# Performance work log

Hardware: AMD Instinct MI355X
Metric: run time of the kernel (lower is better)

The kernel has to match this reference:

```python
"""Hybrid decoder trunk: DEPTH layers of a Griffin-style gated parallel mixer block
(LongNet dilated sliding-window attention + HGRN2 gated linear recurrence), wrapped
in a Conformer-style macaron pair of half-step SwiGLU FFNs, with a per-layer
cross-attention sub-layer into a fixed memory, and a final RMSNorm.

Inputs:
  x          (BATCH, SEQ, D_MODEL) float32   residual stream
  mem        (BATCH, N_MEM, D_MODEL) float32 memory tokens
  positions  (BATCH, SEQ) int32              token positions for rotary
  weights    stacked over layers with a leading DEPTH axis
Output:
  (BATCH, SEQ, D_MODEL) float32
"""
import jax, jax.numpy as jnp
from jax import lax

D_MODEL = 1024
BATCH = 4
SEQ = 4096
DEPTH = 2

N_MEM = 256
ATT_GROUPS = ((128, 1), (512, 4), (2048, 16))
N_ATT_GROUPS = len(ATT_GROUPS)
ATT_HEADS = 4
ATT_HEAD_DIM = 128
ATT_WIDTH = ATT_HEADS * ATT_HEAD_DIM
Q_BLOCK = 128
HGRN_EXPAND = 128
HGRN_WIDTH = D_MODEL
HGRN_HEADS = HGRN_WIDTH // HGRN_EXPAND
HGRN_CHUNK = 64
D_FF = 2816
X_HEADS = 4
X_HEAD_DIM = D_MODEL // X_HEADS
ROPE_THETA = 10000.0
EPS = 1e-6
IN_SIZES = (N_ATT_GROUPS * ATT_WIDTH,) * 3 + (HGRN_WIDTH,) * 4 + (D_MODEL,) * 2
N_IN = sum(IN_SIZES)


def rms_norm(x, g):
    xf = x.astype(jnp.float32)
    y = xf * lax.rsqrt(jnp.mean(xf * xf, axis=-1, keepdims=True) + EPS)
    return (y * g.astype(jnp.float32)).astype(x.dtype)


def swiglu(h, w_gu, w_down):
    gate, up = jnp.split(h @ w_gu, 2, axis=-1)
    return (jax.nn.silu(gate) * up) @ w_down


def rope_tables(positions, dim, dtype):
    inv_freq = ROPE_THETA ** (-jnp.arange(0, dim, 2, dtype=jnp.float32) / dim)
    ang = positions.astype(jnp.float32)[..., None] * inv_freq
    cos = jnp.cos(ang)[:, :, None, None, :].astype(dtype)
    sin = jnp.sin(ang)[:, :, None, None, :].astype(dtype)
    return cos, sin


def apply_rope(x, cos, sin):
    x1, x2 = jnp.split(x, 2, axis=-1)
    return jnp.concatenate([x1 * cos - x2 * sin, x2 * cos + x1 * sin], axis=-1)


def dilated_attention(q, k, v):
    """Causal LongNet-style mixture of dilations.
    q,k,v: (B,T,G,H,dh). Group g query at t attends keys t - j*d_g, j=0..window_g/d_g
    (gathered by stride). Head slot h of all groups is merged by weighting each group's
    output with its softmax denominator (i.e. a joint softmax over the union of keys).
    Returns (B,T,H*dh)."""
    B, T, G, H, dh = q.shape
    n_blk = T // Q_BLOCK
    scale = dh ** -0.5
    k_groups = [k[:, :, gi] for gi in range(G)]
    v_groups = [v[:, :, gi] for gi in range(G)]

    def block(b):
        t0 = b * Q_BLOCK
        tq = t0 + jnp.arange(Q_BLOCK)
        q_blk = lax.dynamic_slice_in_dim(q, t0, Q_BLOCK, axis=1)
        outs, lses = [], []
        for gi, (window, dil) in enumerate(ATT_GROUPS):
            j = jnp.arange(window // dil + 1)
            idx = tq[:, None] - dil * j[None, :]
            valid = idx >= 0
            idx = jnp.maximum(idx, 0)
            k_sel = k_groups[gi][:, idx]
            v_sel = v_groups[gi][:, idx]
            s = jnp.einsum('bqhd,bqjhd->bqhj', q_blk[:, :, gi], k_sel,
                           preferred_element_type=jnp.float32) * scale
            s = jnp.where(valid[None, :, None, :], s, -jnp.inf)
            m = jnp.max(s, axis=-1, keepdims=True)
            p = jnp.exp(s - m)
            den = jnp.sum(p, axis=-1)
            o = jnp.einsum('bqhj,bqjhd->bqhd', p, v_sel.astype(jnp.float32)) / den[..., None]
            outs.append(o)
            lses.append(m[..., 0] + jnp.log(den))
        w = jax.nn.softmax(jnp.stack(lses, axis=-1), axis=-1)
        o = jnp.einsum('bqhgd,bqhg->bqhd', jnp.stack(outs, axis=-2), w)
        return o.astype(q.dtype)

    o = lax.map(block, jnp.arange(n_blk))
    return o.transpose(1, 0, 2, 3, 4).reshape(B, T, H * dh)


def hgrn2_recurrence(q, f_logit, i, lb):
    """HGRN2 chunkwise: f = lb + (1-lb)*sigmoid(f_logit), S_t = diag(f_t) S_{t-1} + (1-f_t) i_t^T,
    o_t = S_t^T q_t. q,f_logit,i: (B,T,H,N); lb: (H*N,). Returns (B,T,H,N) float32."""
    B, T, H, N = q.shape
    C = HGRN_CHUNK
    NC = T // C
    lb = lb.reshape(H, N).astype(jnp.float32)
    f = lb + (1.0 - lb) * jax.nn.sigmoid(f_logit.astype(jnp.float32))
    g = jnp.log(f)
    k = 1.0 - f
    qs = q.astype(jnp.float32) * (N ** -0.5)

    def to_chunks(a):
        return a.reshape(B, NC, C, H, a.shape[-1]).transpose(1, 0, 3, 2, 4)

    causal = jnp.tril(jnp.ones((C, C), dtype=bool))

    def step(S, inp):
        qc, kc, vc, gc = inp
        b = jnp.cumsum(gc, axis=2)
        diff = b[:, :, :, None, :] - b[:, :, None, :, :]
        decay = jnp.exp(jnp.where(causal[:, :, None], diff, -jnp.inf))
        A = jnp.einsum('bhtn,bhsn,bhtsn->bhts', qc, kc, decay)
        o = (jnp.einsum('bhts,bhsv->bhtv', A, vc)
             + jnp.einsum('bhtn,bhnv->bhtv', qc * jnp.exp(b), S))
        b_last = b[:, :, -1:, :]
        S = (jnp.exp(b_last[:, :, 0, :])[..., None] * S
             + jnp.einsum('bhsn,bhsv->bhnv', kc * jnp.exp(b_last - b), vc))
        return S, o

    S0 = jnp.zeros((B, H, N, i.shape[-1]), jnp.float32)
    _, o = lax.scan(step, S0, (to_chunks(qs), to_chunks(k),
                               to_chunks(i.astype(jnp.float32)), to_chunks(g)))
    return o.transpose(1, 0, 3, 2, 4).reshape(B, T, H, -1)


def cross_attention(h, mem_n, wq, wkv, wo):
    B, T, _ = h.shape
    M = mem_n.shape[1]
    q = (h @ wq).reshape(B, T, X_HEADS, X_HEAD_DIM)
    k, v = jnp.split(mem_n @ wkv, 2, axis=-1)
    k = k.reshape(B, M, X_HEADS, X_HEAD_DIM)
    v = v.reshape(B, M, X_HEADS, X_HEAD_DIM)
    s = jnp.einsum('bthd,bmhd->bhtm', q, k, preferred_element_type=jnp.float32) * (X_HEAD_DIM ** -0.5)
    p = jax.nn.softmax(s, axis=-1)
    o = jnp.einsum('bhtm,bmhd->bthd', p, v.astype(jnp.float32)).astype(h.dtype)
    return o.reshape(B, T, X_HEADS * X_HEAD_DIM) @ wo


def setup_inputs(seed: int = 0) -> dict:
    key = jax.random.key(seed)
    ks = iter(jax.random.split(key, 32))
    f32 = jnp.float32

    def w(shape, fan_in):
        return jax.random.normal(next(ks), shape, f32) * (fan_in ** -0.5)

    def gain(shape):
        return 1.0 + 0.02 * jax.random.normal(next(ks), shape, f32)

    L = DEPTH
    return {
        "x": jax.random.normal(next(ks), (BATCH, SEQ, D_MODEL), f32),
        "mem": jax.random.normal(next(ks), (BATCH, N_MEM, D_MODEL), f32),
        "positions": jnp.broadcast_to(jnp.arange(SEQ, dtype=jnp.int32), (BATCH, SEQ)),
        "ffn1_norm": gain((L, D_MODEL)),
        "ffn1_w_gu": w((L, D_MODEL, 2 * D_FF), D_MODEL),
        "ffn1_w_down": w((L, D_FF, D_MODEL), D_FF),
        "mix_norm": gain((L, D_MODEL)),
        "w_in": w((L, D_MODEL, N_IN), D_MODEL),
        "hgrn_lower_bounds": 0.1 * jax.random.normal(next(ks), (L, HGRN_WIDTH), f32),
        "hgrn_head_norm": gain((L, HGRN_WIDTH)),
        "w_att_branch": w((L, ATT_WIDTH, D_MODEL), ATT_WIDTH),
        "w_hgrn_branch": w((L, HGRN_WIDTH, D_MODEL), HGRN_WIDTH),
        "w_mix_out": w((L, D_MODEL, D_MODEL), D_MODEL),
        "xattn_norm": gain((L, D_MODEL)),
        "mem_norm": gain((L, D_MODEL)),
        "xattn_wq": w((L, D_MODEL, X_HEADS * X_HEAD_DIM), D_MODEL),
        "xattn_wkv": w((L, D_MODEL, 2 * X_HEADS * X_HEAD_DIM), D_MODEL),
        "xattn_wo": w((L, X_HEADS * X_HEAD_DIM, D_MODEL), X_HEADS * X_HEAD_DIM),
        "ffn2_norm": gain((L, D_MODEL)),
        "ffn2_w_gu": w((L, D_MODEL, 2 * D_FF), D_MODEL),
        "ffn2_w_down": w((L, D_FF, D_MODEL), D_FF),
        "final_norm": gain((D_MODEL,)),
    }


def reference(x, mem, positions, ffn1_norm, ffn1_w_gu, ffn1_w_down, mix_norm, w_in,
              hgrn_lower_bounds, hgrn_head_norm, w_att_branch, w_hgrn_branch, w_mix_out,
              xattn_norm, mem_norm, xattn_wq, xattn_wkv, xattn_wo,
              ffn2_norm, ffn2_w_gu, ffn2_w_down, final_norm):
    B, T, _ = x.shape
    cos, sin = rope_tables(positions, ATT_HEAD_DIM, x.dtype)
    lb_p = jax.nn.softmax(hgrn_lower_bounds.astype(jnp.float32), axis=0)
    lb_all = jnp.cumsum(lb_p, axis=0) - lb_p[0]
    split_at = [sum(IN_SIZES[:n]) for n in range(1, len(IN_SIZES))]

    for l in range(DEPTH):
        x = x + 0.5 * swiglu(rms_norm(x, ffn1_norm[l]), ffn1_w_gu[l], ffn1_w_down[l])

        h = rms_norm(x, mix_norm[l])
        z = h @ w_in[l]
        q_a, k_a, v_a, q_b, f_b, i_b, og_b, gate_a, gate_b = jnp.split(z, split_at, axis=-1)
        att_shape = (B, T, N_ATT_GROUPS, ATT_HEADS, ATT_HEAD_DIM)
        q_a = apply_rope(q_a.reshape(att_shape), cos, sin)
        k_a = apply_rope(k_a.reshape(att_shape), cos, sin)
        v_a = v_a.reshape(att_shape)
        y_a = dilated_attention(q_a, k_a, v_a) @ w_att_branch[l]

        hg_shape = (B, T, HGRN_HEADS, HGRN_EXPAND)
        o_b = hgrn2_recurrence(q_b.reshape(hg_shape), f_b.reshape(hg_shape),
                               i_b.reshape(hg_shape), lb_all[l])
        o_b = rms_norm(o_b, hgrn_head_norm[l].reshape(HGRN_HEADS, HGRN_EXPAND))
        o_b = o_b.reshape(B, T, HGRN_WIDTH).astype(x.dtype) * jax.nn.silu(og_b)
        y_b = o_b @ w_hgrn_branch[l]

        merged = jax.nn.sigmoid(gate_a) * y_a + jax.nn.sigmoid(gate_b) * y_b
        x = x + merged @ w_mix_out[l]

        x = x + cross_attention(rms_norm(x, xattn_norm[l]), rms_norm(mem, mem_norm[l]),
                                xattn_wq[l], xattn_wkv[l], xattn_wo[l])

        x = x + 0.5 * swiglu(rms_norm(x, ffn2_norm[l]), ffn2_w_gu[l], ffn2_w_down[l])

    return rms_norm(x, final_norm)
```

## Files before the change

### kernel.hip

```cpp
#include <hip/hip_runtime.h>
#include <hip/hip_cooperative_groups.h>
#include <cstdio>
#include <cstdint>
namespace cg = cooperative_groups;
namespace pg8 {
#define PG8_LAS __attribute__((address_space(3)))
typedef unsigned short bf16_t;
typedef short bf16x8 __attribute__((ext_vector_type(8)));
typedef float f32x4 __attribute__((ext_vector_type(4)));
typedef unsigned u32x4 __attribute__((ext_vector_type(4)));
constexpr int BM = 256, BK = 64, HALF = 128, HTB = HALF * BK * 2  , STAGE_BYTES = 8 * HTB, NXCD = 8, WGM = 8;

__host__ __device__ __forceinline__ int lds_byte(int r, int c) { const int st = (r >> 4) * 2 + (c >> 5), rr = r & 15, cc = c & 31, ob = rr * 64 + cc * 2; return st * 1024 + (ob ^ (((ob >> 9) & 1) << 5)); }
__host__ __device__ __forceinline__ void stage_rc(int b, int& R, int& C) { const int st = b / 1024, sb = b % 1024, swz = sb ^ (((sb >> 9) & 1) << 5); R = (st >> 1) * 16 + swz / 64; C = (st & 1) * 32 + (swz % 64) / 2; }
__host__ __device__ __forceinline__ int perm32(int rho) { const int n = rho >> 4, i = rho & 15; return 8 * (i >> 2) + 4 * n + (i & 3); }

struct Unit { int pm, pn; };
struct Gemm { const bf16_t* A; const bf16_t* Bt; int M, N, K, lda, ldb; };

struct StaticOrder {
    int nM, nN, nwg, G, c;
    __host__ __device__ void init(int M, int N, int G_, int c_) { nM = M / BM; nN = N / BM; nwg = nM * nN; G = G_; c = c_; }
    __host__ __device__ bool next(int i, Unit& u) const {
        const long L = (long)i * G + c; if (L >= nwg) return false;
// ... 379 lines not shown
            u32x4 o1 = (u32x4){0u, 0u, 0u, 0u}, o2 = o1;
            if (uu >= 0) { const size_t tok = (size_t)(tokbase + (uu << dsh)); const bf16* kp = Z + tok * NATT + colk + 8 * pc;
                rope8(*(const u32x4*)kp, *(const u32x4*)(kp + 64), cosT + tok * 64 + 8 * pc, sinT + tok * 64 + 8 * pc, o1, o2); }
            *(LAS u32x4*)(KL + kk * KSTR + 16 * pc) = o1; *(LAS u32x4*)(KL + kk * KSTR + 128 + 16 * pc) = o2;
        }
#pragma unroll
        for (int i = 0; i < 8; ++i) {
            const int p = tid + 512 * i, kk = p >> 4, cb = p & 15, uu = u0 - 128 + kk;
            u32x4 x = (u32x4){0u, 0u, 0u, 0u};
            if (uu >= 0) x = *(const u32x4*)(Z + (size_t)(tokbase + (uu << dsh)) * NATT + colv + 8 * cb);
            const unsigned base = (unsigned)((((kk >> 2) ^ (cb & 7)) << 3) + (kk & 3) * 2);
#pragma unroll
            for (int jj = 0; jj < 8; ++jj) *(LAS unsigned short*)(VL + (8 * cb + jj) * VSTR + base) = (unsigned short)(x[jj >> 1] >> (16 * (jj & 1)));
        }
        const int qi = 16 * wid + fr; const size_t tq = (size_t)(tokbase + ((u0 + qi) << dsh));
        bf16x8 qf[4];
#pragma unroll
        for (int k2 = 0; k2 < 2; ++k2) { const int i0 = 32 * k2 + 8 * fq; const bf16* qp = Z + tq * NATT + colq + i0; u32x4 o1, o2;
            rope8(*(const u32x4*)qp, *(const u32x4*)(qp + 64), cosT + tq * 64 + i0, sinT + tq * 64 + i0, o1, o2); qf[k2] = mk8(o1); qf[k2 + 2] = mk8(o2); }
        __syncthreads();
        const int tw = wid & ~1;
        f32x4 s[10];
#pragma unroll
        for (int tix = 0; tix < 10; ++tix) { s[tix] = (f32x4){0.f, 0.f, 0.f, 0.f}; const int kt = tw + tix;
#pragma unroll
            for (int k4 = 0; k4 < 4; ++k4) { const bf16x8 av = *(const LAS bf16x8*)(KL + (16 * kt + fr) * KSTR + (32 * k4 + 8 * fq) * 2); s[tix] = MFMA16(av, qf[k4], s[tix]); } }
        const float scale = 0.08838834764831845f; float mx = -INFINITY;
#pragma unroll
        for (int tix = 0; tix < 10; ++tix)
#pragma unroll
            for (int e = 0; e < 4; ++e) { const int kk = 16 * (tw + tix) + 4 * fq + e; const bool ok = (kk >= qi) && (kk <= qi + 128) && (u0 - 128 + kk >= 0);
                const float v = ok ? s[tix][e] * scale : -INFINITY; s[tix][e] = v; mx = fmaxf(mx, v); }
        mx = fmaxf(mx, __shfl_xor(mx, 16)); mx = fmaxf(mx, __shfl_xor(mx, 32));
        float den = 0.f;
#pragma unroll
        for (int tix = 0; tix < 10; ++tix)
#pragma unroll
            for (int e = 0; e < 4; ++e) { const float p = __expf(s[tix][e] - mx); s[tix][e] = p; den += p; }
        den += __shfl_xor(den, 16); den += __shfl_xor(den, 32);
        bf16x8 pf[5];
#pragma unroll
        for (int pp = 0; pp < 5; ++pp) { u32x4 pw; pw.x = pk2(s[2 * pp][0], s[2 * pp][1]); pw.y = pk2(s[2 * pp][2], s[2 * pp][3]); pw.z = pk2(s[2 * pp + 1][0], s[2 * pp + 1][1]); pw.w = pk2(s[2 * pp + 1][2], s[2 * pp + 1][3]); pf[pp] = mk8(pw); }
        f32x4 o[8];
#pragma unroll
        for (int dt = 0; dt < 8; ++dt) { o[dt] = (f32x4){0.f, 0.f, 0.f, 0.f};
            const int dh = 16 * dt + fr, sw = (2 * dt + (fr >> 3)) & 7;
            const LAS unsigned char* va = VL + dh * VSTR + 32 * tw + ((fq ^ sw) << 3); const LAS unsigned char* vb2 = VL + dh * VSTR + 32 * tw + (((fq + 4) ^ sw) << 3);
#pragma unroll
            for (int pp = 0; pp < 5; ++pp) { const s16x4 lo = *(const LAS s16x4*)(va + 64 * pp), hi = *(const LAS s16x4*)(vb2 + 64 * pp);
                const bf16x8 vb = __builtin_shufflevector(lo, hi, 0, 1, 2, 3, 4, 5, 6, 7); o[dt] = MFMA16(pf[pp], vb, o[dt]); }
        }
        const float inv = 1.0f / den, lse = mx + __logf(den);
#pragma unroll
        for (int e = 0; e < 4; ++e) { const float iq = __shfl(inv, 4 * fq + e);
            bf16* op = OG + (size_t)(tokbase + ((u0 + 16 * wid + 4 * fq + e) << dsh)) * 1536 + colq + fr;
#pragma unroll
            for (int dt = 0; dt < 8; ++dt) op[16 * dt] = (bf16)f2bf(o[dt][e] * iq); }
        if (lane < 16) LSE[tq * 12 + g * 4 + h] = lse;
    }
}

DI void merge_phase(const bf16* OG, const float* LSE, bf16* AO, int gtid, int NGT) {
    for (int idx = gtid; idx < M * 64; idx += NGT) {
        const int tok = idx >> 6, h = (idx >> 4) & 3, c = idx & 15;
        const float l0 = LSE[(size_t)tok * 12 + h], l1 = LSE[(size_t)tok * 12 + 4 + h], l2 = LSE[(size_t)tok * 12 + 8 + h];
        const float mx = fmaxf(l0, fmaxf(l1, l2)); float w0 = __expf(l0 - mx), w1 = __expf(l1 - mx), w2 = __expf(l2 - mx); const float inv = 1.0f / (w0 + w1 + w2); w0 *= inv; w1 *= inv; w2 *= inv;
        const bf16* p = OG + (size_t)tok * 1536 + h * 128 + 8 * c;
        const u32x4 a = *(const u32x4*)p, b = *(const u32x4*)(p + 512), d = *(const u32x4*)(p + 1024); u32x4 o;
#pragma unroll
        for (int q = 0; q < 4; ++q) o[q] = pk2(w0 * lo16(a[q]) + w1 * lo16(b[q]) + w2 * lo16(d[q]), w0 * hi16(a[q]) + w1 * hi16(b[q]) + w2 * hi16(d[q]));
        *(u32x4*)(AO + (size_t)tok * 512 + h * 128 + 8 * c) = o;
    }
}

DI void xattn_stage_vt(LAS unsigned char* VL, const bf16* memVT, int b, int h, int hh, int tid) {
#pragma unroll
    for (int i = 0; i < 8; ++i) { const int p = tid + 512 * i, dhr = p >> 5, c = p & 31;
        const u32x4 x = *(const u32x4*)(memVT + (size_t)(h * 256 + 128 * hh + dhr) * MROWS + b * NMEM + 8 * c);
        u32x2 lo, hi; lo.x = x.x; lo.y = x.y; hi.x = x.z; hi.y = x.w;
        *(LAS u32x2*)(VL + vt_off(dhr, 2 * c)) = lo; *(LAS u32x2*)(VL + vt_off(dhr, 2 * c + 1)) = hi; }
}
DI void xattn_phase(LAS unsigned char* L, const bf16* Qx, const bf16* memK, const bf16* memVT, bf16* Ox, int G, int bid, int tid) {
    const int wid = __builtin_amdgcn_readfirstlane(tid >> 6), lane = tid & 63, fr = lane & 15, fq = lane >> 4;
    LAS unsigned char* KL = L; LAS unsigned char* VL = L + KL_BYTES;
    for (int unit = bid; unit < 512; unit += G) {
        const int j = unit & 31, h = (unit >> 5) & 3, b = unit >> 7;
        const int tok0 = b * T + 128 * j; const size_t tq = (size_t)(tok0 + 16 * wid + fr);
        bf16x8 qf[8];
#pragma unroll
        for (int k = 0; k < 8; ++k) qf[k] = *(const bf16x8*)(Qx + tq * D + h * 256 + 32 * k + 8 * fq);
        f32x4 s[16];
#pragma unroll
        for (int kt = 0; kt < 16; ++kt) s[kt] = (f32x4){0.f, 0.f, 0.f, 0.f};
#pragma unroll
        for (int hh = 0; hh < 2; ++hh) {
            __syncthreads();
#pragma unroll
            for (int i = 0; i < 8; ++i) { const int p = tid + 512 * i, m = p >> 4, cb = p & 15;
                *(LAS u32x4*)(KL + m * KSTR + 16 * cb) = *(const u32x4*)(memK + (size_t)(b * NMEM + m) * D + h * 256 + 128 * hh + 8 * cb); }
            if (hh == 0) xattn_stage_vt(VL, memVT, b, h, 0, tid);
            __syncthreads();
#pragma unroll
            for (int kt = 0; kt < 16; ++kt)
#pragma unroll
                for (int k4 = 0; k4 < 4; ++k4) { const bf16x8 av = *(const LAS bf16x8*)(KL + (16 * kt + fr) * KSTR + (32 * k4 + 8 * fq) * 2); s[kt] = MFMA16(av, qf[4 * hh + k4], s[kt]); }
        }
        float mx = -INFINITY;
#pragma unroll
        for (int kt = 0; kt < 16; ++kt)
#pragma unroll
            for (int e = 0; e < 4; ++e) { const float v = s[kt][e] * 0.0625f; s[kt][e] = v; mx = fmaxf(mx, v); }
        mx = fmaxf(mx, __shfl_xor(mx, 16)); mx = fmaxf(mx, __shfl_xor(mx, 32));
        float den = 0.f;
#pragma unroll
        for (int kt = 0; kt < 16; ++kt)
#pragma unroll
            for (int e = 0; e < 4; ++e) { const float p = __expf(s[kt][e] - mx); s[kt][e] = p; den += p; }
        den += __shfl_xor(den, 16); den += __shfl_xor(den, 32);
        bf16x8 pf[8];
#pragma unroll
        for (int pp = 0; pp < 8; ++pp) { u32x4 pw; pw.x = pk2(s[2 * pp][0], s[2 * pp][1]); pw.y = pk2(s[2 * pp][2], s[2 * pp][3]); pw.z = pk2(s[2 * pp + 1][0], s[2 * pp + 1][1]); pw.w = pk2(s[2 * pp + 1][2], s[2 * pp + 1][3]); pf[pp] = mk8(pw); }
        const float inv = 1.0f / den; float iq[4];
#pragma unroll
        for (int e = 0; e < 4; ++e) iq[e] = __shfl(inv, 4 * fq + e);
#pragma unroll
        for (int hh = 0; hh < 2; ++hh) {
            if (hh == 1) { __syncthreads(); xattn_stage_vt(VL, memVT, b, h, 1, tid); __syncthreads(); }
            f32x4 o[8];
#pragma unroll
            for (int dt = 0; dt < 8; ++dt) { o[dt] = (f32x4){0.f, 0.f, 0.f, 0.f};
                const int dh = 16 * dt + fr, sw = (2 * dt + (fr >> 3)) & 7;
                const LAS unsigned char* va = VL + dh * VSTR + ((fq ^ sw) << 3); const LAS unsigned char* vb2 = VL + dh * VSTR + (((fq + 4) ^ sw) << 3);
#pragma unroll
                for (int pp = 0; pp < 8; ++pp) { const s16x4 lo = *(const LAS s16x4*)(va + 64 * pp), hi = *(const LAS s16x4*)(vb2 + 64 * pp);
                    const bf16x8 vb = __builtin_shufflevector(lo, hi, 0, 1, 2, 3, 4, 5, 6, 7); o[dt] = MFMA16(pf[pp], vb, o[dt]); }
            }
#pragma unroll
            for (int e = 0; e < 4; ++e) { bf16* op = Ox + (size_t)(tok0 + 16 * wid + 4 * fq + e) * D + h * 256 + 128 * hh + fr;
#pragma unroll
                for (int dt = 0; dt < 8; ++dt) op[16 * dt] = (bf16)f2bf(o[dt][e] * iq[e]); }
        }
    }
}

constexpr int H1_QA = 0, H1_KA = 64 * 272, H1_VT = 2 * 64 * 272, H1_TOT = H1_VT + 128 * 144;
template <bool DRY> DI void hgrn1_phase(LAS unsigned char* L, bf16* Z2, const float* lbraw, int layer, float* DEC, unsigned long long* OI, int G, int bid, int tid) {
    const int wid = __builtin_amdgcn_readfirstlane(tid >> 6), lane = tid & 63, fr = lane & 15, fq = lane >> 4;
    const int n = tid & 127, rg = tid >> 7, tt = wid & 3, vh = wid >> 2;
    LAS float* TOT = (LAS float*)(L + H1_TOT);
    for (int unit = bid; unit < 2048; unit += G) {
        const int c = unit & 63, h = (unit >> 6) & 7, b = unit >> 9, tok0 = b * T + 64 * c, ch = h * 128 + n;
        float lbv = 0.f;
        if (layer > 0) { const float e0 = lbraw[ch], e1 = lbraw[D + ch]; lbv = 1.0f / (1.0f + expf(e0 - e1)); }
        float q[16], cs[16], kg[16]; unsigned short vr[16]; unsigned short ogr[16];
#pragma unroll
        for (int vi = 0; vi < 4; ++vi)
#pragma unroll
            for (int e = 0; e < 4; ++e) ogr[4 * vi + e] = Z2[(size_t)(tok0 + 16 * tt + 4 * fq + e) * NH2 + 3072 + h * 128 + 16 * (4 * vh + vi) + fr];
        bf16* base = Z2 + (size_t)(tok0 + 16 * rg) * NH2 + ch;
#pragma unroll
        for (int r = 0; r < 16; ++r) { const bf16* p = base + (size_t)r * NH2; q[r] = bf2f(p[0]); cs[r] = bf2f(p[1024]); vr[r] = p[2048]; }
        float run = 0.f;
#pragma unroll
        for (int r = 0; r < 16; ++r) { const float fl = cs[r]; const float sg = 1.0f / (1.0f + __expf(-fl)); const float f = lbv + (1.0f - lbv) * sg;
            kg[r] = (1.0f - lbv) / (1.0f + __expf(fl)); run += __logf(f); cs[r] = run; }
        asm volatile("s_waitcnt vmcnt(0)" ::: "memory");
        TOT[rg * 128 + n] = run;
        __syncthreads();
        const float t0 = TOT[n], t1 = TOT[128 + n], t2 = TOT[256 + n], t3 = TOT[384 + n];
        const float off = rg == 0 ? 0.f : (rg == 1 ? t0 : (rg == 2 ? t0 + t1 : t0 + t1 + t2));
        const float bmid = t0 + t1, blast = (t0 + t1) + (t2 + t3);
        const float qscale = 0.08838834764831845f;
        float kh[16];
#pragma unroll
        for (int r = 0; r < 16; ++r) { const float bt = off + cs[r]; const float qs = q[r] * qscale; const int row = 16 * rg + r;
            if (!DRY) base[(size_t)r * NH2] = (bf16)f2bf(qs * __expf(bt));
            *(LAS unsigned short*)(L + H1_QA + row * 272 + n * 2) = (unsigned short)f2bf(qs * __expf(bt - bmid));
            *(LAS unsigned short*)(L + H1_KA + row * 272 + n * 2) = (unsigned short)f2bf(kg[r] * __expf(bmid - bt));
            kh[r] = kg[r] * __expf(blast - bt); }
        u32x4 k0, k1, v0, v1;
#pragma unroll
        for (int qd = 0; qd < 4; ++qd) { k0[qd] = pk2(kh[2 * qd], kh[2 * qd + 1]); k1[qd] = pk2(kh[8 + 2 * qd], kh[9 + 2 * qd]);
            v0[qd] = (unsigned)vr[2 * qd] | ((unsigned)vr[2 * qd + 1] << 16); v1[qd] = (unsigned)vr[8 + 2 * qd] | ((unsigned)vr[9 + 2 * qd] << 16); }
        bf16* slot = Z2 + (size_t)(tok0 + (n >> 1)) * NH2 + h * 128 + (n & 1) * 64 + 16 * rg;
        if (!DRY) { *(u32x4*)(slot + 1024) = k0; *(u32x4*)(slot + 1024 + 8) = k1;
        *(u32x4*)(slot + 2048) = v0; *(u32x4*)(slot + 2048 + 8) = v1; }
        *(LAS u32x4*)(L + H1_VT + n * 144 + 32 * rg) = v0; *(LAS u32x4*)(L + H1_VT + n * 144 + 32 * rg + 16) = v1;
        if (!DRY && rg == 0) DEC[(size_t)unit * 128 + n] = __expf(blast);
        __syncthreads();
        bf16x8 bq[4];
#pragma unroll
        for (int k4 = 0; k4 < 4; ++k4) bq[k4] = *(const LAS bf16x8*)(L + H1_QA + (16 * tt + fr) * 272 + (32 * k4 + 8 * fq) * 2);
        f32x4 at[4];
#pragma unroll
        for (int st = 0; st < 4; ++st) { at[st] = (f32x4){0.f, 0.f, 0.f, 0.f};
            if (st <= tt) {
#pragma unroll
                for (int k4 = 0; k4 < 4; ++k4) { const bf16x8 av = *(const LAS bf16x8*)(L + H1_KA + (16 * st + fr) * 272 + (32 * k4 + 8 * fq) * 2); at[st] = MFMA16(av, bq[k4], at[st]); }
                if (st == tt) {
#pragma unroll
                    for (int e = 0; e < 4; ++e) if (4 * fq + e > fr) at[st][e] = 0.f; }
            } }
        bf16x8 pf[2];
#pragma unroll
        for (int pp = 0; pp < 2; ++pp) { u32x4 pw; pw.x = pk2(at[2 * pp][0], at[2 * pp][1]); pw.y = pk2(at[2 * pp][2], at[2 * pp][3]); pw.z = pk2(at[2 * pp + 1][0], at[2 * pp + 1][1]); pw.w = pk2(at[2 * pp + 1][2], at[2 * pp + 1][3]); pf[pp] = mk8(pw); }
#pragma unroll
        for (int vi = 0; vi < 4; ++vi) { const int vt = 4 * vh + vi; f32x4 o = (f32x4){0.f, 0.f, 0.f, 0.f};
#pragma unroll
            for (int pp = 0; pp < 2; ++pp) { const LAS unsigned char* vp = L + H1_VT + (16 * vt + fr) * 144 + (32 * pp + 4 * fq) * 2;
                const s16x4 lo = *(const LAS s16x4*)vp, hi = *(const LAS s16x4*)(vp + 32);
                const bf16x8 vb = __builtin_shufflevector(lo, hi, 0, 1, 2, 3, 4, 5, 6, 7); o = MFMA16(pf[pp], vb, o); }
            if (!DRY) OI[((size_t)(unit * 4 + tt) * 8 + vt) * 64 + lane] = (unsigned long long)pk2(o[0], o[1]) | ((unsigned long long)pk2(o[2], o[3]) << 32);
            float gsv[4];
#pragma unroll
            for (int e = 0; e < 4; ++e) { const float gv = bf2f(ogr[4 * vi + e]); gsv[e] = gv * sigmoidf_(gv); }
            const int P = (tt * 8 + vt) * 64 + lane;
            if (!DRY) *(unsigned long long*)(Z2 + (size_t)(tok0 + (P >> 5)) * NH2 + 3072 + h * 128 + (P & 31) * 4) = (unsigned long long)pk2(gsv[0], gsv[1]) | ((unsigned long long)pk2(gsv[2], gsv[3]) << 32); }
    }
}

constexpr int H2_BUF = 36352, H2_KHT = 17408, H2_DEC = 35840, H2_RS = 2 * H2_BUF;
template <bool DRY> DI void hgrn2_phase(LAS unsigned char* L, bf16* Z2, const float* DEC, const unsigned long long* OI, const float* gain, int bh, int tid) {
    const int w = __builtin_amdgcn_readfirstlane(tid >> 6), lane = tid & 63, fr = lane & 15, fq = lane >> 4;
    const int b = bh >> 3, h = bh & 7, unit0 = bh * 64, vcol = 16 * w + fr;
    const float gn = gain[h * 128 + vcol];
    LAS float* RS = (LAS float*)(L + H2_RS);
    u32x4 sq[2], sk[2]; f32x4 sd = (f32x4){0.f, 0.f, 0.f, 0.f};
#define H2_LOAD(cc) do { const int tok0_ = b * T + 64 * (cc); _Pragma("unroll") for (int i = 0; i < 2; ++i) { const int p = tid + 512 * i, row = p >> 4, cb = p & 15; \
        const bf16* rp = Z2 + (size_t)(tok0_ + row) * NH2 + h * 128 + 8 * cb; sq[i] = *(const u32x4*)rp; sk[i] = *(const u32x4*)(rp + 1024); } \
        if (tid < 32) sd = *(const f32x4*)(DEC + (size_t)(unit0 + (cc)) * 128 + 4 * tid); } while (0)
#define H2_WRITE(bi) do { LAS unsigned char* B_ = L + (bi) * H2_BUF; _Pragma("unroll") for (int i = 0; i < 2; ++i) { const int p = tid + 512 * i, row = p >> 4, cb = p & 15; \
        *(LAS u32x4*)(B_ + row * 272 + 16 * cb) = sq[i]; *(LAS u32x4*)(B_ + H2_KHT + (2 * row + (cb >> 3)) * 144 + 16 * (cb & 7)) = sk[i]; } \
        if (tid < 32) *(LAS f32x4*)(B_ + H2_DEC + 16 * tid) = sd; } while (0)
#define H2_PRIV(cc, VT_, OI_, GS_) do { const int tok0_ = b * T + 64 * (cc); \
        const bf16* vp_ = Z2 + (size_t)(tok0_ + (vcol >> 1)) * NH2 + 2048 + h * 128 + (vcol & 1) * 64 + 8 * fq; VT_[0] = *(const u32x4*)vp_; VT_[1] = *(const u32x4*)(vp_ + 32); \
        _Pragma("unroll") for (int tt_ = 0; tt_ < 4; ++tt_) { OI_[tt_] = OI[((size_t)((unit0 + (cc)) * 4 + tt_) * 8 + w) * 64 + lane]; const int P_ = (tt_ * 8 + w) * 64 + lane; \
            GS_[tt_] = *(const unsigned long long*)(Z2 + (size_t)(tok0_ + (P_ >> 5)) * NH2 + 3072 + h * 128 + (P_ & 31) * 4); } } while (0)
    u32x4 vtf[2]; unsigned long long oi[4], gs[4];
    H2_LOAD(0); H2_WRITE(0); H2_PRIV(0, vtf, oi, gs);
    if (tid < 192) RS[tid] = 0.f;
    f32x4 S[8];
#pragma unroll
    for (int nt = 0; nt < 8; ++nt) S[nt] = (f32x4){0.f, 0.f, 0.f, 0.f};
    __syncthreads();
    for (int c = 0; c < 64; ++c) {
        LAS unsigned char* Bc = L + (c & 1) * H2_BUF;
        LAS float* RSc = RS + (c % 3) * 64;
        asm volatile("" : "+v"(vtf[0]), "+v"(vtf[1]), "+v"(oi[0]), "+v"(oi[1]), "+v"(oi[2]), "+v"(oi[3]), "+v"(gs[0]), "+v"(gs[1]), "+v"(gs[2]), "+v"(gs[3]));
        u32x4 nvt[2]; unsigned long long noi[4], ngs[4];
        const int cn = c + 1 < 64 ? c + 1 : c;
        H2_LOAD(cn); H2_PRIV(cn, nvt, noi, ngs);
        bf16x8 qa[4][4];
#pragma unroll
        for (int tt = 0; tt < 4; ++tt)
#pragma unroll
            for (int np = 0; np < 4; ++np) { const LAS unsigned char* qp = Bc + (16 * tt + fr) * 272 + (32 * np + 4 * fq) * 2;
                const s16x4 lo = *(const LAS s16x4*)qp, hi = *(const LAS s16x4*)(qp + 32); qa[tt][np] = __builtin_shufflevector(lo, hi, 0, 1, 2, 3, 4, 5, 6, 7); }
        bf16x8 sb[4];
#pragma unroll
        for (int np = 0; np < 4; ++np) { u32x4 pw; pw.x = pk2(S[2 * np][0], S[2 * np][1]); pw.y = pk2(S[2 * np][2], S[2 * np][3]); pw.z = pk2(S[2 * np + 1][0], S[2 * np + 1][1]); pw.w = pk2(S[2 * np + 1][2], S[2 * np + 1][3]); sb[np] = mk8(pw); }
        f32x4 o[4];
#pragma unroll
        for (int tt = 0; tt < 4; ++tt) { const unsigned lo = (unsigned)oi[tt], hi = (unsigned)(oi[tt] >> 32); o[tt] = (f32x4){lo16(lo), hi16(lo), lo16(hi), hi16(hi)}; }
#pragma unroll
        for (int np = 0; np < 4; ++np)
#pragma unroll
            for (int tt = 0; tt < 4; ++tt) o[tt] = MFMA16(qa[tt][np], sb[np], o[tt]);
#pragma unroll
        for (int tt = 0; tt < 4; ++tt)
#pragma unroll
            for (int e = 0; e < 4; ++e) { const float q2 = row16_sum(o[tt][e] * o[tt][e]);
                if (fr == 0) __hip_atomic_fetch_add(RSc + 16 * tt + 4 * fq + e, q2, __ATOMIC_RELAXED, __HIP_MEMORY_SCOPE_WORKGROUP); }
        if (tid < 64) RS[((c + 1) % 3) * 64 + tid] = 0.f;
        LBAR();
        const int tok0 = b * T + 64 * c;
#pragma unroll
        for (int tt = 0; tt < 4; ++tt) { const f32x4 rs = *(const LAS f32x4*)(RSc + 16 * tt + 4 * fq);
            const unsigned glo = (unsigned)gs[tt], ghi = (unsigned)(gs[tt] >> 32); const float gv[4] = {lo16(glo), hi16(glo), lo16(ghi), hi16(ghi)};
#pragma unroll
            for (int e = 0; e < 4; ++e) { const float rstd = 1.0f / sqrtf(rs[e] * (1.0f / 128.0f) + EPS);
                const float ov_ = o[tt][e] * rstd * gn * gv[e];
                if (!DRY || ov_ == 12345.678f) Z2[(size_t)(tok0 + 16 * tt + 4 * fq + e) * NH2 + 3072 + h * 128 + vcol] = (bf16)f2bf(ov_); } }
        bf16x8 ka[8][2];
#pragma unroll
        for (int nt = 0; nt < 8; ++nt)
#pragma unroll
            for (int ks = 0; ks < 2; ++ks) ka[nt][ks] = *(const LAS bf16x8*)(Bc + H2_KHT + (16 * nt + fr) * 144 + (32 * ks + 8 * fq) * 2);
#pragma unroll
        for (int nt = 0; nt < 8; ++nt) { const f32x4 dv = *(const LAS f32x4*)(Bc + H2_DEC + (16 * nt + 4 * fq) * 4); S[nt] = S[nt] * dv; }
#pragma unroll
        for (int ks = 0; ks < 2; ++ks)
#pragma unroll
            for (int nt = 0; nt < 8; ++nt) S[nt] = MFMA16(ka[nt][ks], mk8(vtf[ks]), S[nt]);
        if (c + 1 < 64) H2_WRITE((c + 1) & 1);
        vtf[0] = nvt[0]; vtf[1] = nvt[1];
#pragma unroll
        for (int i = 0; i < 4; ++i) { oi[i] = noi[i]; gs[i] = ngs[i]; }
        LBAR();
    }
#undef H2_LOAD
#undef H2_WRITE
#undef H2_PRIV
}

#define XB_TMO      128
#define XB_XCNT(j)  (256  + 64 * (j))
#define XB_XSUB(j)  (1280 + 64 * (j))
#define XB_XGEN(j)  (2304 + 64 * (j))
#define XB_TOP      3328
#define XB_TOPGEN   3392
#define XCD_BAR_WORDS 3456
#define XB_SPIN_CAP (1u << 18)

__device__ __forceinline__ unsigned xb_ld(unsigned* p)              { return __hip_atomic_load(p, __ATOMIC_RELAXED, __HIP_MEMORY_SCOPE_AGENT); }
__device__ __forceinline__ unsigned xb_add(unsigned* p, unsigned v) { return __hip_atomic_fetch_add(p, v, __ATOMIC_RELAXED, __HIP_MEMORY_SCOPE_AGENT); }
__device__ __forceinline__ unsigned xb_xcc_id() { return (unsigned)__builtin_amdgcn_s_getreg((3 << 11) | 20) & 0xFu; }
#define XB_SPIN(cond, bar) do { unsigned _sp = 0; while (cond) { __builtin_amdgcn_s_sleep(1); \
    if ((++_sp & 255u) == 0u) { if (xb_ld(&(bar)[XB_TMO])) break; if (_sp > XB_SPIN_CAP) { atomicAdd(&(bar)[XB_TMO], 1u); break; } } } } while (0)

struct XcdBarrier {
    unsigned* bar; unsigned x;
    volatile LAS unsigned* st;
};

__device__ __forceinline__ XcdBarrier xcd_barrier_post(unsigned* bar, volatile LAS unsigned* st) {
    XcdBarrier b; b.bar = bar; b.x = xb_xcc_id(); b.st = st;
    if (threadIdx.x == 0) (void)xb_add(&bar[XB_XCNT(b.x)], 1u);
    return b;
}
__device__ __forceinline__ void xcd_barrier_complete(unsigned* bar, unsigned x, unsigned& nloc, unsigned& nx) {
    const unsigned G = gridDim.x * gridDim.y * gridDim.z;
    unsigned sum, cnt, mine, sp = 0u;
    for (;;) {
        sum = 0u; cnt = 0u; mine = 0u;
#pragma unroll
        for (unsigned j = 0; j < 16; ++j) { const unsigned c = xb_ld(&bar[XB_XCNT(j)]); sum += c; cnt += (c > 0u) ? 1u : 0u; mine = (j == x) ? c : mine; }
        if (sum == G) break;
        __builtin_amdgcn_s_sleep(1);
        if ((++sp & 255u) == 0u) { if (xb_ld(&bar[XB_TMO])) break; if (sp > XB_SPIN_CAP) { atomicAdd(&bar[XB_TMO], 1u); break; } }
    }
    nloc = mine > 0u ? mine : 1u; nx = cnt > 0u ? cnt : 1u;
}

__device__ __forceinline__ void xcd_barrier(const XcdBarrier& b) {
    asm volatile("s_waitcnt vmcnt(0)" ::: "memory");
    __syncthreads();
    if (threadIdx.x == 0) {
        unsigned* bar = b.bar;
        __builtin_amdgcn_s_waitcnt(0);
        unsigned nloc = b.st[0], nx = b.st[1];
        if (nloc == 0u) { xcd_barrier_complete(bar, b.x, nloc, nx); b.st[0] = nloc; b.st[1] = nx; }
        const unsigned old = xb_add(&bar[XB_XSUB(b.x)], 1u);
        const unsigned gen = old / nloc;
        if (old + 1u == (gen + 1u) * nloc) {
            __builtin_amdgcn_fence(__ATOMIC_RELEASE, "agent");
            asm volatile("s_waitcnt vmcnt(0)" ::: "memory");
            const unsigned og = xb_add(&bar[XB_TOP], 1u);
            const unsigned tg = og / nx;
            if (og + 1u == (tg + 1u) * nx) xb_add(&bar[XB_TOPGEN], 1u);
            else XB_SPIN(xb_ld(&bar[XB_TOPGEN]) == tg, bar);
            __builtin_amdgcn_fence(__ATOMIC_ACQUIRE, "agent");
            xb_add(&bar[XB_XGEN(b.x)], 1u);
            asm volatile("s_waitcnt vmcnt(0)" ::: "memory");
        } else {
            XB_SPIN(xb_ld(&bar[XB_XGEN(b.x)]) == gen, bar);
            __builtin_amdgcn_fence(__ATOMIC_ACQUIRE, "agent");
            asm volatile("s_waitcnt vmcnt(0)" ::: "memory");
        }
    }
    __syncthreads();
}

#ifndef PROBE_SYNC
#define PROBE_SYNC 0
#endif
#ifndef PROBE_ATT
#define PROBE_ATT 0
#endif
#ifndef PROBE_GEMM
#define PROBE_GEMM 0
#endif
#ifndef PROBE_HG
#define PROBE_HG 0
#endif
#ifndef PROBE_CONV
#define PROBE_CONV 0
#endif
#define GSYNC() do { xcd_barrier(xbar); if (PROBE_SYNC) xcd_barrier(xbar); } while (0)
#define REP(n) for (int rep_ = 0; rep_ < 1 + (n); ++rep_)
#define FRESH() unsigned char* ws = a.ws; asm volatile("" : "+s"(ws)); int tid = threadIdx.x; asm volatile("" : "+v"(tid)); \
    const int lane = tid & 63, wave = __builtin_amdgcn_readfirstlane(tid >> 6); int G = gridDim.x, bid = blockIdx.x; asm volatile("" : "+s"(G), "+s"(bid)); \
    const int gw = bid * 8 + wave, NGW = G * 8, gtid = bid * 512 + tid, NGT = G * 512; float* X = a.out; asm volatile("" : "+s"(X)); \
    bf16* Xb = (bf16*)(ws + WS_XB); float* ssq = (float*)(ws + WS_SSQ); bf16* Z = (bf16*)(ws + WS_Z); \
    (void)lane; (void)gw; (void)NGW; (void)gtid; (void)NGT; (void)Xb; (void)ssq; (void)Z; (void)X;

__global__ void __launch_bounds__(512, 2) fwd_megakernel(Args a) {
    extern __shared__ __attribute__((aligned(16))) unsigned char lds_raw[];
    LAS unsigned char* L = (LAS unsigned char*)lds_raw;
    volatile LAS unsigned* MISC = (volatile LAS unsigned*)(L + LDS_BYTES - 64);
    if (threadIdx.x < 16) MISC[threadIdx.x] = 0u;
    __syncthreads();
    const XcdBarrier xbar = xcd_barrier_post((unsigned*)(a.ws + WS_CTL), MISC);

    REP(PROBE_CONV) { FRESH(); conv_weights(a, 0, L, gw, NGW, wave, lane); }
    { FRESH(); prologue_misc(a, gw, NGW, lane, gtid, NGT); }
    cg::this_grid().sync();

    for (int l = 0; l < 2; ++l) {
        if (l > 0) { REP(PROBE_CONV) { FRESH(); conv_weights(a, l, L, gw, NGW, wave, lane); } GSYNC(); }
        REP(PROBE_GEMM) { FRESH(); run_gemm(L, Xb, D, (const bf16*)(ws + W_GU1), D, M, 2 * DFF, D, G, bid, EpiSwiglu{Z, ssq}); }
        GSYNC();
        { FRESH(); run_gemm(L, Z, DFF, (const bf16*)(ws + W_DN1), DFF, M, D, DFF, G, bid, EpiResid{l == 0 ? (const float*)a.in[0] : X, X, Xb, ssq, 0.5f}); }
        GSYNC();
        REP(PROBE_GEMM) { FRESH(); run_gemm(L, Xb, D, (const bf16*)(ws + W_IN), D, M, NATT, D, G, bid, EpiZ{Z, NATT, ssq}); }
        GSYNC();
        REP(PROBE_ATT) { FRESH(); dil_attn_phase(L, Z, (const float*)(ws + WS_COS), (const float*)(ws + WS_SIN), (bf16*)(ws + WS_OG), (float*)(ws + WS_LSE), G, bid, tid); }
        GSYNC();
        REP(PROBE_GEMM) { FRESH(); run_gemm(L, Xb, D, (const bf16*)(ws + W_IN) + (size_t)NATT * D, D, M, NH2, D, G, bid, EpiZ{Z, NH2, ssq}); }
        { FRESH(); merge_phase((const bf16*)(ws + WS_OG), (const float*)(ws + WS_LSE), (bf16*)(ws + WS_AO), gtid, NGT); }
        GSYNC();
#if PROBE_HG
        { FRESH(); hgrn1_phase<true>(L, Z, (const float*)a.in[8], l, (float*)(ws + WS_DEC), (unsigned long long*)(ws + WS_OG), G, bid, tid); }
#endif
        { FRESH(); hgrn1_phase<false>(L, Z, (const float*)a.in[8], l, (float*)(ws + WS_DEC), (unsigned long long*)(ws + WS_OG), G, bid, tid); }
        GSYNC();
        { FRESH();
#if PROBE_HG
          if (bid < 32) { hgrn2_phase<true>(L, Z, (const float*)(ws + WS_DEC), (const unsigned long long*)(ws + WS_OG), (const float*)a.in[9] + (size_t)l * D, bid, tid); __syncthreads(); }
#endif
          if (bid < 32) hgrn2_phase<false>(L, Z, (const float*)(ws + WS_DEC), (const unsigned long long*)(ws + WS_OG), (const float*)a.in[9] + (size_t)l * D, bid, tid);
          else {
            const bf16* memN = (const bf16*)(ws + WS_MEMN) + (size_t)l * MROWS * D; const bf16* Wkv = (const bf16*)(ws + W_KV);
            run_gemm(L, memN, D, Wkv, D, MROWS, D, D, G - 32, bid - 32, EpiZ{(bf16*)(ws + WS_MEMK), D, nullptr});
            run_gemm(L, Wkv + (size_t)D * D, D, memN, D, D, MROWS, D, G - 32, G - 1 - bid, EpiZ{(bf16*)(ws + WS_MEMVT), MROWS, nullptr});
          } }
        GSYNC();
        REP(PROBE_GEMM) { FRESH(); run_gemm(L, Xb, D, (const bf16*)(ws + W_IN) + (size_t)(NATT + NH2) * D, D, M, 2048, D, G, bid, EpiZ{Z, NH2, ssq}); }
        GSYNC();
        { FRESH(); run_gemm(L, (const bf16*)(ws + WS_AO), 512, (const bf16*)(ws + W_AB), 512, M, D, 512, G, bid, EpiGate<false>{Z, NH2, Z + 2048, NH2}); }
        { FRESH(); run_gemm(L, Z + 3072, NH2, (const bf16*)(ws + W_HB), D, M, D, D, G, bid, EpiGate<true>{Z + 1024, NH2, Z + 2048, NH2}); }
        GSYNC();
        { FRESH(); run_gemm(L, Z + 2048, NH2, (const bf16*)(ws + W_MO), D, M, D, D, G, bid, EpiResid{X, X, Xb, ssq, 1.0f}); }
        GSYNC();
        REP(PROBE_GEMM) { FRESH(); run_gemm(L, Xb, D, (const bf16*)(ws + W_Q), D, M, D, D, G, bid, EpiZ{Z, D, ssq}); }
        GSYNC();
        REP(PROBE_ATT) { FRESH(); xattn_phase(L, Z, (const bf16*)(ws + WS_MEMK), (const bf16*)(ws + WS_MEMVT), Z + (size_t)M * D, G, bid, tid); }
        GSYNC();
        { FRESH(); run_gemm(L, Z + (size_t)M * D, D, (const bf16*)(ws + W_O), D, M, D, D, G, bid, EpiResid{X, X, Xb, ssq, 1.0f}); }
        GSYNC();
        REP(PROBE_GEMM) { FRESH(); run_gemm(L, Xb, D, (const bf16*)(ws + W_GU2), D, M, 2 * DFF, D, G, bid, EpiSwiglu{Z, ssq}); }
        GSYNC();
        { FRESH(); run_gemm(L, Z, DFF, (const bf16*)(ws + W_DN2), DFF, M, D, DFF, G, bid, EpiResid{X, X, Xb, ssq, 0.5f}); }
        GSYNC();
    }
    { FRESH();
      const float* fg = (const float*)a.in[21];
      for (int m = gw; m < M; m += NGW) {
        f32x4* xr = (f32x4*)(X + (size_t)m * D) + lane; const f32x4* gr = (const f32x4*)fg + lane;
        f32x4 v[4]; float s = 0.f;
#pragma unroll
        for (int j = 0; j < 4; ++j) { v[j] = xr[64 * j]; s += (v[j][0] * v[j][0] + v[j][1] * v[j][1]) + (v[j][2] * v[j][2] + v[j][3] * v[j][3]); }
        const float rs = 1.0f / sqrtf(wave_sum(s) * (1.0f / D) + EPS);
#pragma unroll
        for (int j = 0; j < 4; ++j) xr[64 * j] = v[j] * rs * gr[64 * j];
      } }
}

extern "C" void kernel_launch(void* const* d_in, const int* in_sizes, int n_in, void* d_out, int out_size, void* d_ws, size_t ws_size, hipStream_t stream) {
    static int grid = 0;
    if (grid == 0) {
        if (n_in != 22 || out_size != M * D || ws_size < WS_END) { fprintf(stderr, "kernel_launch: unexpected shapes (n_in %d out %d ws %zu)\n", n_in, out_size, ws_size); grid = -1; return; }
        int dev = 0, cus = 0, per_cu = 0;
        hipGetDevice(&dev); hipDeviceGetAttribute(&cus, hipDeviceAttributeMultiprocessorCount, dev);
        hipFuncSetAttribute((const void*)fwd_megakernel, hipFuncAttributeMaxDynamicSharedMemorySize, LDS_BYTES);
        hipOccupancyMaxActiveBlocksPerMultiprocessor(&per_cu, (const void*)fwd_megakernel, 512, LDS_BYTES);
        if (per_cu < 1) { fprintf(stderr, "kernel_launch: occupancy query reports %d blocks per CU\n", per_cu); grid = -1; return; }
        grid = cus;
        if (grid < 64) { fprintf(stderr, "kernel_launch: too few CUs (%d)\n", grid); grid = -1; return; }
    }
    if (grid < 0) return;
    if (hipMemsetAsync((char*)d_ws + WS_CTL, 0, CTL_BYTES, stream) != hipSuccess) { fprintf(stderr, "kernel_launch: memset failed\n"); return; }
    Args a{};
    for (int i = 0; i < 22; ++i) a.in[i] = d_in[i];
    a.out = (float*)d_out; a.ws = (unsigned char*)d_ws;
    void* args[] = {&a};
    hipError_t e = hipLaunchCooperativeKernel((const void*)fwd_megakernel, dim3(grid), dim3(512), args, LDS_BYTES, stream);
    if (e != hipSuccess) fprintf(stderr, "cooperative launch failed: %s (grid %d)\n", hipGetErrorString(e), grid);
}
```

Measured before the change: 4.065 ms.

## Move HGRN head RMSNorm and output gating out of recurrence into separate phase

The sequential hgrn2 recurrence, which runs on only 32 blocks, no longer does the per-row RMSNorm reduction through LDS atomics, the extra barrier, or the gate loads. It now writes raw bf16 outputs (with swapped MFMA operand order to get a transposed fragment layout), and a new grid-wide hgrn3 phase applies the norm, gain and silu gate. hgrn1 stops computing and writing the silu gate, and the forget-gate math reuses the sigmoid instead of a second exp. The cost is an extra grid barrier and an extra pass over the outputs, in exchange for shortening the serial critical path.

New measurement: 3.648 ms. 1.11x faster.

```diff
diff --git a/kernel.hip b/kernel.hip
--- a/kernel.hip
+++ b/kernel.hip
@@ -555,18 +555,14 @@
         const int c = unit & 63, h = (unit >> 6) & 7, b = unit >> 9, tok0 = b * T + 64 * c, ch = h * 128 + n;
         float lbv = 0.f;
         if (layer > 0) { const float e0 = lbraw[ch], e1 = lbraw[D + ch]; lbv = 1.0f / (1.0f + expf(e0 - e1)); }
-        float q[16], cs[16], kg[16]; unsigned short vr[16]; unsigned short ogr[16];
-#pragma unroll
-        for (int vi = 0; vi < 4; ++vi)
-#pragma unroll
-            for (int e = 0; e < 4; ++e) ogr[4 * vi + e] = Z2[(size_t)(tok0 + 16 * tt + 4 * fq + e) * NH2 + 3072 + h * 128 + 16 * (4 * vh + vi) + fr];
+        float q[16], cs[16], kg[16]; unsigned short vr[16];
         bf16* base = Z2 + (size_t)(tok0 + 16 * rg) * NH2 + ch;
 #pragma unroll
         for (int r = 0; r < 16; ++r) { const bf16* p = base + (size_t)r * NH2; q[r] = bf2f(p[0]); cs[r] = bf2f(p[1024]); vr[r] = p[2048]; }
         float run = 0.f;
 #pragma unroll
-        for (int r = 0; r < 16; ++r) { const float fl = cs[r]; const float sg = 1.0f / (1.0f + __expf(-fl)); const float f = lbv + (1.0f - lbv) * sg;
-            kg[r] = (1.0f - lbv) / (1.0f + __expf(fl)); run += __logf(f); cs[r] = run; }
+        for (int r = 0; r < 16; ++r) { const float fl = cs[r]; const float sg = __builtin_amdgcn_rcpf(1.0f + __expf(-fl)); const float f = lbv + (1.0f - lbv) * sg;
+            kg[r] = (1.0f - lbv) * (1.0f - sg); run += __logf(f); cs[r] = run; }
         asm volatile("s_waitcnt vmcnt(0)" ::: "memory");
         TOT[rg * 128 + n] = run;
         __syncthreads();
@@ -612,22 +608,16 @@
 #pragma unroll
             for (int pp = 0; pp < 2; ++pp) { const LAS unsigned char* vp = L + H1_VT + (16 * vt + fr) * 144 + (32 * pp + 4 * fq) * 2;
                 const s16x4 lo = *(const LAS s16x4*)vp, hi = *(const LAS s16x4*)(vp + 32);
-                const bf16x8 vb = __builtin_shufflevector(lo, hi, 0, 1, 2, 3, 4, 5, 6, 7); o = MFMA16(pf[pp], vb, o); }
+                const bf16x8 vb = __builtin_shufflevector(lo, hi, 0, 1, 2, 3, 4, 5, 6, 7); o = MFMA16(vb, pf[pp], o); }
             if (!DRY) OI[((size_t)(unit * 4 + tt) * 8 + vt) * 64 + lane] = (unsigned long long)pk2(o[0], o[1]) | ((unsigned long long)pk2(o[2], o[3]) << 32);
-            float gsv[4];
-#pragma unroll
-            for (int e = 0; e < 4; ++e) { const float gv = bf2f(ogr[4 * vi + e]); gsv[e] = gv * sigmoidf_(gv); }
-            const int P = (tt * 8 + vt) * 64 + lane;
-            if (!DRY) *(unsigned long long*)(Z2 + (size_t)(tok0 + (P >> 5)) * NH2 + 3072 + h * 128 + (P & 31) * 4) = (unsigned long long)pk2(gsv[0], gsv[1]) | ((unsigned long long)pk2(gsv[2], gsv[3]) << 32); }
-    }
-}
-
-constexpr int H2_BUF = 36352, H2_KHT = 17408, H2_DEC = 35840, H2_RS = 2 * H2_BUF;
-template <bool DRY> DI void hgrn2_phase(LAS unsigned char* L, bf16* Z2, const float* DEC, const unsigned long long* OI, const float* gain, int bh, int tid) {
+            }
+    }
+}
+
+constexpr int H2_BUF = 36352, H2_KHT = 17408, H2_DEC = 35840;
+template <bool DRY> DI void hgrn2_phase(LAS unsigned char* L, bf16* Z2, const float* DEC, const unsigned long long* OI, int bh, int tid) {
     const int w = __builtin_amdgcn_readfirstlane(tid >> 6), lane = tid & 63, fr = lane & 15, fq = lane >> 4;
     const int b = bh >> 3, h = bh & 7, unit0 = bh * 64, vcol = 16 * w + fr;
-    const float gn = gain[h * 128 + vcol];
-    LAS float* RS = (LAS float*)(L + H2_RS);
     u32x4 sq[2], sk[2]; f32x4 sd = (f32x4){0.f, 0.f, 0.f, 0.f};
 #define H2_LOAD(cc) do { const int tok0_ = b * T + 64 * (cc); _Pragma("unroll") for (int i = 0; i < 2; ++i) { const int p = tid + 512 * i, row = p >> 4, cb = p & 15; \
         const bf16* rp = Z2 + (size_t)(tok0_ + row) * NH2 + h * 128 + 8 * cb; sq[i] = *(const u32x4*)rp; sk[i] = *(const u32x4*)(rp + 1024); } \
@@ -635,24 +625,21 @@
 #define H2_WRITE(bi) do { LAS unsigned char* B_ = L + (bi) * H2_BUF; _Pragma("unroll") for (int i = 0; i < 2; ++i) { const int p = tid + 512 * i, row = p >> 4, cb = p & 15; \
         *(LAS u32x4*)(B_ + row * 272 + 16 * cb) = sq[i]; *(LAS u32x4*)(B_ + H2_KHT + (2 * row + (cb >> 3)) * 144 + 16 * (cb & 7)) = sk[i]; } \
         if (tid < 32) *(LAS f32x4*)(B_ + H2_DEC + 16 * tid) = sd; } while (0)
-#define H2_PRIV(cc, VT_, OI_, GS_) do { const int tok0_ = b * T + 64 * (cc); \
+#define H2_PRIV(cc, VT_, OI_) do { const int tok0_ = b * T + 64 * (cc); \
         const bf16* vp_ = Z2 + (size_t)(tok0_ + (vcol >> 1)) * NH2 + 2048 + h * 128 + (vcol & 1) * 64 + 8 * fq; VT_[0] = *(const u32x4*)vp_; VT_[1] = *(const u32x4*)(vp_ + 32); \
-        _Pragma("unroll") for (int tt_ = 0; tt_ < 4; ++tt_) { OI_[tt_] = OI[((size_t)((unit0 + (cc)) * 4 + tt_) * 8 + w) * 64 + lane]; const int P_ = (tt_ * 8 + w) * 64 + lane; \
-            GS_[tt_] = *(const unsigned long long*)(Z2 + (size_t)(tok0_ + (P_ >> 5)) * NH2 + 3072 + h * 128 + (P_ & 31) * 4); } } while (0)
-    u32x4 vtf[2]; unsigned long long oi[4], gs[4];
-    H2_LOAD(0); H2_WRITE(0); H2_PRIV(0, vtf, oi, gs);
-    if (tid < 192) RS[tid] = 0.f;
+        _Pragma("unroll") for (int tt_ = 0; tt_ < 4; ++tt_) OI_[tt_] = OI[((size_t)((unit0 + (cc)) * 4 + tt_) * 8 + w) * 64 + lane]; } while (0)
+    u32x4 vtf[2]; unsigned long long oi[4];
+    H2_LOAD(0); H2_WRITE(0); H2_PRIV(0, vtf, oi);
     f32x4 S[8];
 #pragma unroll
     for (int nt = 0; nt < 8; ++nt) S[nt] = (f32x4){0.f, 0.f, 0.f, 0.f};
     __syncthreads();
     for (int c = 0; c < 64; ++c) {
         LAS unsigned char* Bc = L + (c & 1) * H2_BUF;
-        LAS float* RSc = RS + (c % 3) * 64;
-        asm volatile("" : "+v"(vtf[0]), "+v"(vtf[1]), "+v"(oi[0]), "+v"(oi[1]), "+v"(oi[2]), "+v"(oi[3]), "+v"(gs[0]), "+v"(gs[1]), "+v"(gs[2]), "+v"(gs[3]));
-        u32x4 nvt[2]; unsigned long long noi[4], ngs[4];
+        asm volatile("" : "+v"(vtf[0]), "+v"(vtf[1]), "+v"(oi[0]), "+v"(oi[1]), "+v"(oi[2]), "+v"(oi[3]));
+        u32x4 nvt[2]; unsigned long long noi[4];
         const int cn = c + 1 < 64 ? c + 1 : c;
-        H2_LOAD(cn); H2_PRIV(cn, nvt, noi, ngs);
+        H2_LOAD(cn); H2_PRIV(cn, nvt, noi);
         bf16x8 qa[4][4];
 #pragma unroll
         for (int tt = 0; tt < 4; ++tt)
@@ -668,22 +655,12 @@
 #pragma unroll
         for (int np = 0; np < 4; ++np)
 #pragma unroll
-            for (int tt = 0; tt < 4; ++tt) o[tt] = MFMA16(qa[tt][np], sb[np], o[tt]);
-#pragma unroll
-        for (int tt = 0; tt < 4; ++tt)
-#pragma unroll
-            for (int e = 0; e < 4; ++e) { const float q2 = row16_sum(o[tt][e] * o[tt][e]);
-                if (fr == 0) __hip_atomic_fetch_add(RSc + 16 * tt + 4 * fq + e, q2, __ATOMIC_RELAXED, __HIP_MEMORY_SCOPE_WORKGROUP); }
-        if (tid < 64) RS[((c + 1) % 3) * 64 + tid] = 0.f;
-        LBAR();
+            for (int tt = 0; tt < 4; ++tt) o[tt] = MFMA16(sb[np], qa[tt][np], o[tt]);
         const int tok0 = b * T + 64 * c;
-#pragma unroll
-        for (int tt = 0; tt < 4; ++tt) { const f32x4 rs = *(const LAS f32x4*)(RSc + 16 * tt + 4 * fq);
-            const unsigned glo = (unsigned)gs[tt], ghi = (unsigned)(gs[tt] >> 32); const float gv[4] = {lo16(glo), hi16(glo), lo16(ghi), hi16(ghi)};
-#pragma unroll
-            for (int e = 0; e < 4; ++e) { const float rstd = 1.0f / sqrtf(rs[e] * (1.0f / 128.0f) + EPS);
-                const float ov_ = o[tt][e] * rstd * gn * gv[e];
-                if (!DRY || ov_ == 12345.678f) Z2[(size_t)(tok0 + 16 * tt + 4 * fq + e) * NH2 + 3072 + h * 128 + vcol] = (bf16)f2bf(ov_); } }
+        if (!DRY) {
+#pragma unroll
+            for (int tt = 0; tt < 4; ++tt) *(unsigned long long*)(Z2 + (size_t)(tok0 + 16 * tt + fr) * NH2 + h * 128 + 16 * w + 4 * fq) = (unsigned long long)pk2(o[tt][0], o[tt][1]) | ((unsigned long long)pk2(o[tt][2], o[tt][3]) << 32);
+        } else { asm volatile("" :: "v"(o[0]), "v"(o[1]), "v"(o[2]), "v"(o[3])); }
         bf16x8 ka[8][2];
 #pragma unroll
         for (int nt = 0; nt < 8; ++nt)
@@ -698,12 +675,30 @@
         if (c + 1 < 64) H2_WRITE((c + 1) & 1);
         vtf[0] = nvt[0]; vtf[1] = nvt[1];
 #pragma unroll
-        for (int i = 0; i < 4; ++i) { oi[i] = noi[i]; gs[i] = ngs[i]; }
+        for (int i = 0; i < 4; ++i) oi[i] = noi[i];
         LBAR();
     }
 #undef H2_LOAD
 #undef H2_WRITE
 #undef H2_PRIV
+}
+DI void hgrn3_phase(bf16* Z2, const float* gain, int gtid, int NGT) {
+    for (int idx = gtid; idx < M * 8 * 16; idx += NGT) {
+        const int j = idx & 15, item = idx >> 4, h = item & 7, tok = item >> 3;
+        const bf16* op = Z2 + (size_t)tok * NH2 + h * 128 + 8 * j; bf16* gp = Z2 + (size_t)tok * NH2 + 3072 + h * 128 + 8 * j;
+        const u32x4 ov = *(const u32x4*)op, gv = *(const u32x4*)gp;
+        const f32x4 g0 = *(const f32x4*)(gain + h * 128 + 8 * j), g1 = *(const f32x4*)(gain + h * 128 + 8 * j + 4);
+        float of[8], gf[8]; float ss = 0.f;
+#pragma unroll
+        for (int q = 0; q < 4; ++q) { of[2 * q] = lo16(ov[q]); of[2 * q + 1] = hi16(ov[q]); gf[2 * q] = lo16(gv[q]); gf[2 * q + 1] = hi16(gv[q]); ss += of[2 * q] * of[2 * q] + of[2 * q + 1] * of[2 * q + 1]; }
+        ss = row16_sum(ss);
+        const float rstd = __builtin_amdgcn_rsqf(ss * (1.0f / 128.0f) + EPS);
+        float r[8];
+#pragma unroll
+        for (int q = 0; q < 8; ++q) { const float gn = q < 4 ? g0[q & 3] : g1[q & 3]; r[q] = of[q] * rstd * gn * (gf[q] * __builtin_amdgcn_rcpf(1.0f + __expf(-gf[q]))); }
+        u32x4 w; w.x = pk2(r[0], r[1]); w.y = pk2(r[2], r[3]); w.z = pk2(r[4], r[5]); w.w = pk2(r[6], r[7]);
+        *(u32x4*)gp = w;
+    }
 }
 
 #define XB_TMO      128
@@ -791,9 +786,9 @@
 #endif
 #define GSYNC() do { xcd_barrier(xbar); if (PROBE_SYNC) xcd_barrier(xbar); } while (0)
 #define REP(n) for (int rep_ = 0; rep_ < 1 + (n); ++rep_)
-#define FRESH() unsigned char* ws = a.ws; asm volatile("" : "+s"(ws)); int tid = threadIdx.x; asm volatile("" : "+v"(tid)); \
+#define FRESH() size_t zoff_ = 0; asm volatile("" : "+s"(zoff_)); unsigned char* ws = a.ws + zoff_; int tid = threadIdx.x; asm volatile("" : "+v"(tid)); \
     const int lane = tid & 63, wave = __builtin_amdgcn_readfirstlane(tid >> 6); int G = gridDim.x, bid = blockIdx.x; asm volatile("" : "+s"(G), "+s"(bid)); \
-    const int gw = bid * 8 + wave, NGW = G * 8, gtid = bid * 512 + tid, NGT = G * 512; float* X = a.out; asm volatile("" : "+s"(X)); \
+    const int gw = bid * 8 + wave, NGW = G * 8, gtid = bid * 512 + tid, NGT = G * 512; float* X = (float*)((unsigned char*)a.out + zoff_); \
     bf16* Xb = (bf16*)(ws + WS_XB); float* ssq = (float*)(ws + WS_SSQ); bf16* Z = (bf16*)(ws + WS_Z); \
     (void)lane; (void)gw; (void)NGW; (void)gtid; (void)NGT; (void)Xb; (void)ssq; (void)Z; (void)X;
 
@@ -822,21 +817,23 @@
         REP(PROBE_GEMM) { FRESH(); run_gemm(L, Xb, D, (const bf16*)(ws + W_IN) + (size_t)NATT * D, D, M, NH2, D, G, bid, EpiZ{Z, NH2, ssq}); }
         { FRESH(); merge_phase((const bf16*)(ws + WS_OG), (const float*)(ws + WS_LSE), (bf16*)(ws + WS_AO), gtid, NGT); }
         GSYNC();
-#if PROBE_HG
+#if PROBE_HG & 1
         { FRESH(); hgrn1_phase<true>(L, Z, (const float*)a.in[8], l, (float*)(ws + WS_DEC), (unsigned long long*)(ws + WS_OG), G, bid, tid); }
 #endif
         { FRESH(); hgrn1_phase<false>(L, Z, (const float*)a.in[8], l, (float*)(ws + WS_DEC), (unsigned long long*)(ws + WS_OG), G, bid, tid); }
         GSYNC();
         { FRESH();
-#if PROBE_HG
-          if (bid < 32) { hgrn2_phase<true>(L, Z, (const float*)(ws + WS_DEC), (const unsigned long long*)(ws + WS_OG), (const float*)a.in[9] + (size_t)l * D, bid, tid); __syncthreads(); }
+#if PROBE_HG & 2
+          if (bid < 32) { hgrn2_phase<true>(L, Z, (const float*)(ws + WS_DEC), (const unsigned long long*)(ws + WS_OG), bid, tid); __syncthreads(); }
 #endif
-          if (bid < 32) hgrn2_phase<false>(L, Z, (const float*)(ws + WS_DEC), (const unsigned long long*)(ws + WS_OG), (const float*)a.in[9] + (size_t)l * D, bid, tid);
+          if (bid < 32) hgrn2_phase<false>(L, Z, (const float*)(ws + WS_DEC), (const unsigned long long*)(ws + WS_OG), bid, tid);
           else {
             const bf16* memN = (const bf16*)(ws + WS_MEMN) + (size_t)l * MROWS * D; const bf16* Wkv = (const bf16*)(ws + W_KV);
             run_gemm(L, memN, D, Wkv, D, MROWS, D, D, G - 32, bid - 32, EpiZ{(bf16*)(ws + WS_MEMK), D, nullptr});
             run_gemm(L, Wkv + (size_t)D * D, D, memN, D, D, MROWS, D, G - 32, G - 1 - bid, EpiZ{(bf16*)(ws + WS_MEMVT), MROWS, nullptr});
           } }
+        GSYNC();
+        { FRESH(); hgrn3_phase(Z, (const float*)a.in[9] + (size_t)l * D, gtid, NGT); }
         GSYNC();
         REP(PROBE_GEMM) { FRESH(); run_gemm(L, Xb, D, (const bf16*)(ws + W_IN) + (size_t)(NATT + NH2) * D, D, M, 2048, D, G, bid, EpiZ{Z, NH2, ssq}); }
         GSYNC();
```
